# Optimization experiments

Hardware: AMD Instinct MI355X
Metric: run time of the kernel (lower is better)

## Reference

```python
import math
import jax, jax.numpy as jnp
from jax import lax
import numpy as np

D_MODEL = 1024
BATCH = 1
SEQ = 16384
DEPTH = 1

EPS = 1e-6
SSM_WIDTH = 512
SSM_GROUP = 16
SSM_GROUPS = SSM_WIDTH // SSM_GROUP
SSM_STATE = 64
DT_MIN = 1e-3
DT_MAX = 1e-1
NSA_HEADS = 8
NSA_KV_HEADS = 2
GQA_RATIO = NSA_HEADS // NSA_KV_HEADS
HEAD_DIM = 64
NSA_WIDTH = NSA_HEADS * HEAD_DIM
KV_WIDTH = NSA_KV_HEADS * HEAD_DIM
CMP_LEN = 32
CMP_STRIDE = 16
CMP_HIDDEN = 256
SLC_LEN = 64
N_SEL = 16
N_LOCAL = 2
WINDOW = 512
Q_BLOCK = 128
BIG = 1e4
REL_BUCKETS = 32
REL_MAX_DIST = 128
D_FF = -(-8 * D_MODEL // (3 * 256)) * 256

IN_SIZES = [SSM_WIDTH, NSA_WIDTH] + [KV_WIDTH] * 6 + [3 * NSA_HEADS, 2 * D_MODEL]
IN_COLS = sum(IN_SIZES)
IN_SPLITS = [int(v) for v in np.cumsum(IN_SIZES)[:-1]]


def rmsnorm(x, g):
    x32 = x.astype(jnp.float32)
    y = x32 * lax.rsqrt(jnp.mean(x32 * x32, axis=-1, keepdims=True) + EPS)
    return (y * g.astype(jnp.float32)).astype(x.dtype)


def masked_softmax(logits, mask):
    l = jnp.where(mask, logits.astype(jnp.float32), -1e30)
    m = jnp.max(l, axis=-1, keepdims=True)
    p = jnp.exp(l - m) * mask
    return p / jnp.maximum(jnp.sum(p, axis=-1, keepdims=True), 1e-30)


def t5_bucket(dist):
    n = jnp.maximum(dist, 0)
    max_exact = REL_BUCKETS // 2
    nf = jnp.maximum(n, 1).astype(jnp.float32)
    large = max_exact + (jnp.log(nf / max_exact) / math.log(REL_MAX_DIST / max_exact)
                         * (REL_BUCKETS - max_exact)).astype(jnp.int32)
    large = jnp.minimum(large, REL_BUCKETS - 1)
    return jnp.where(n < max_exact, n, large)


def head_bias(rel_bias, dist):
    b = rel_bias.astype(jnp.float32)[t5_bucket(dist)]
    b = b.reshape(dist.shape + (NSA_KV_HEADS, GQA_RATIO))
    return jnp.transpose(b, (2, 3, 0, 1))


def s5_mixer(u, a_re, a_im, log_dt, b_re, b_im, c_re, c_im, d, w_glu):
    bsz, s, _ = u.shape
    f32 = jnp.float32
    lam = lax.complex(a_re.astype(f32), a_im.astype(f32))
    dt = jnp.exp(log_dt.astype(f32))[:, None]
    lam_bar = jnp.exp(lam * dt)
    b = lax.complex(b_re.astype(f32), b_im.astype(f32))
    b_bar = ((lam_bar - 1.0) / lam)[..., None] * b
    c = lax.complex(c_re.astype(f32), c_im.astype(f32))
    ug = u.astype(f32).reshape(bsz, s, SSM_GROUPS, SSM_GROUP)
    bu = jnp.einsum("bsgc,gpc->bsgp", ug.astype(jnp.complex64), b_bar)
    a = jnp.broadcast_to(lam_bar, bu.shape)

    def combine(e1, e2):
        a1, x1 = e1
        a2, x2 = e2
        return a1 * a2, a2 * x1 + x2

    _, states = lax.associative_scan(combine, (a, bu), axis=1)
    y = jnp.einsum("bsgp,gcp->bsgc", states, c).real \
        + d.astype(f32).reshape(SSM_GROUPS, SSM_GROUP) * ug
    y = y.reshape(bsz, s, SSM_WIDTH).astype(u.dtype)
    z = jax.nn.gelu(y)
    return z * jax.nn.sigmoid(z @ w_glu)


def compress(k, pos, w1, w2):
    bsz, s = k.shape[0], k.shape[1]
    n_cmp = (s - CMP_LEN) // CMP_STRIDE + 1
    idx = np.arange(n_cmp)[:, None] * CMP_STRIDE + np.arange(CMP_LEN)[None, :]
    blocks = k[:, idx] + pos[None, None, :, None, :]
    blocks = jnp.transpose(blocks, (0, 1, 3, 2, 4)).reshape(bsz, n_cmp, NSA_KV_HEADS, CMP_LEN * HEAD_DIM)
    return jax.nn.gelu(blocks @ w1) @ w2


def nsa_mixer(q, kc, vc, ks, vs, kw, vw, gates, rel_bias):
    bsz, s = q.shape[0], q.shape[1]
    n_cmp = kc.shape[1]
    n_slc = s // SLC_LEN
    n_sel = min(N_SEL, n_slc)
    n_qblk = s // Q_BLOCK
    cmp_end = jnp.asarray(np.arange(n_cmp) * CMP_STRIDE + CMP_LEN - 1, dtype=jnp.int32)
    ratio = SLC_LEN // CMP_STRIDE
    front = CMP_LEN // CMP_STRIDE - 1
    w_ov = [float(v) for v in np.convolve(np.ones(ratio), np.ones(CMP_LEN // CMP_STRIDE))]
    back = ratio * n_slc + len(w_ov) - 1 - front - n_cmp
    ks_t = jnp.transpose(ks.reshape(bsz, n_slc, SLC_LEN, NSA_KV_HEADS, HEAD_DIM), (0, 3, 1, 2, 4))
    vs_t = jnp.transpose(vs.reshape(bsz, n_slc, SLC_LEN, NSA_KV_HEADS, HEAD_DIM), (0, 3, 1, 2, 4))
    pad_w = ((0, 0), (WINDOW, 0), (0, 0), (0, 0))
    kw_pad = jnp.pad(kw, pad_w)
    vw_pad = jnp.pad(vw, pad_w)
    tab_t = rel_bias.astype(jnp.float32).T.reshape(NSA_KV_HEADS, GQA_RATIO, REL_BUCKETS)
    bi = jnp.arange(bsz).reshape(bsz, 1, 1, 1)
    gi = jnp.arange(NSA_KV_HEADS).reshape(1, NSA_KV_HEADS, 1, 1)
    gi6 = jnp.arange(NSA_KV_HEADS).reshape(1, NSA_KV_HEADS, 1, 1, 1, 1)
    ri6 = jnp.arange(GQA_RATIO).reshape(1, 1, GQA_RATIO, 1, 1, 1)
    blk = jnp.arange(n_slc)

    def block(i):
        s0 = i * Q_BLOCK
        t = s0 + jnp.arange(Q_BLOCK)
        qb = lax.dynamic_slice_in_dim(q, s0, Q_BLOCK, axis=1)
        gb = lax.dynamic_slice_in_dim(gates, s0, Q_BLOCK, axis=1)
        dist_c = t[:, None] - cmp_end[None, :]
        logit_c = jnp.einsum("bqgrd,bngd->bgrqn", qb, kc) + head_bias(rel_bias, dist_c)
        p_c = masked_softmax(logit_c, dist_c >= 0)
        o_c = jnp.einsum("bgrqn,bngd->bqgrd", p_c.astype(vc.dtype), vc)
        imp = jnp.pad(p_c.sum(axis=2), ((0, 0), (0, 0), (0, 0), (front, back)))
        p_slc = sum(w_ov[o] * imp[..., o:o + ratio * n_slc:ratio] for o in range(len(w_ov)))
        cur = t // SLC_LEN
        valid = blk[None, :] <= cur[:, None]
        forced = valid & ((blk[None, :] == 0) | (blk[None, :] >= cur[:, None] - (N_LOCAL - 1)))
        score = jnp.where(forced, BIG, jnp.where(valid, p_slc, -BIG))
        _, sel = lax.top_k(score, n_sel)
        ks_g = ks_t[bi, gi, sel]
        vs_g = vs_t[bi, gi, sel]
        pos_s = sel[..., None] * SLC_LEN + jnp.arange(SLC_LEN)
        dist_s = t[None, None, :, None, None] - pos_s
        bias_s = tab_t[gi6, ri6, t5_bucket(dist_s)[:, :, None]]
        logit_s = jnp.einsum("bqgrd,bgqksd->bgrqks", qb, ks_g) + bias_s
        kflat = n_sel * SLC_LEN
        p_s = masked_softmax(logit_s.reshape(bsz, NSA_KV_HEADS, GQA_RATIO, Q_BLOCK, kflat),
                             (dist_s >= 0).reshape(bsz, NSA_KV_HEADS, 1, Q_BLOCK, kflat))
        o_s = jnp.einsum("bgrqk,bgqkd->bqgrd", p_s.astype(vs.dtype),
                         vs_g.reshape(bsz, NSA_KV_HEADS, Q_BLOCK, kflat, HEAD_DIM))
        kwb = lax.dynamic_slice_in_dim(kw_pad, s0, WINDOW + Q_BLOCK, axis=1)
        vwb = lax.dynamic_slice_in_dim(vw_pad, s0, WINDOW + Q_BLOCK, axis=1)
        pos_w = s0 - WINDOW + jnp.arange(WINDOW + Q_BLOCK)
        dist_w = t[:, None] - pos_w[None, :]
        mask_w = (dist_w >= 0) & (dist_w < WINDOW) & (pos_w[None, :] >= 0)
        logit_w = jnp.einsum("bqgrd,bkgd->bgrqk", qb, kwb) + head_bias(rel_bias, dist_w)
        p_w = masked_softmax(logit_w, mask_w)
        o_w = jnp.einsum("bgrqk,bkgd->bqgrd", p_w.astype(vw.dtype), vwb)
        o = gb[..., 0:1] * o_c + gb[..., 1:2] * o_s + gb[..., 2:3] * o_w
        return o.reshape(bsz, Q_BLOCK, NSA_WIDTH)

    out = lax.map(block, jnp.arange(n_qblk))
    return jnp.transpose(out, (1, 0, 2, 3)).reshape(bsz, s, NSA_WIDTH)


def setup_inputs(seed: int = 0) -> dict:
    key = jax.random.key(seed)
    ks = jax.random.split(key, 32)
    nrm = lambda k, shape, scale: jax.random.normal(k, shape, jnp.float32) * scale
    L = DEPTH
    n_idx = jnp.arange(SSM_STATE, dtype=jnp.float32)
    return {
        "x": nrm(ks[0], (BATCH, SEQ, D_MODEL), 1.0),
        "norm_mix_g": 1.0 + nrm(ks[1], (L, D_MODEL), 0.01),
        "w_in": nrm(ks[2], (L, D_MODEL, IN_COLS), D_MODEL ** -0.5),
        "ssm_a_re": -0.5 + nrm(ks[3], (L, SSM_GROUPS, SSM_STATE), 0.01),
        "ssm_a_im": math.pi * n_idx + nrm(ks[4], (L, SSM_GROUPS, SSM_STATE), 0.01),
        "ssm_log_dt": jax.random.uniform(ks[5], (L, SSM_GROUPS), jnp.float32,
                                         math.log(DT_MIN), math.log(DT_MAX)),
        "ssm_b_re": nrm(ks[6], (L, SSM_GROUPS, SSM_STATE, SSM_GROUP), (2 * SSM_GROUP) ** -0.5),
        "ssm_b_im": nrm(ks[7], (L, SSM_GROUPS, SSM_STATE, SSM_GROUP), (2 * SSM_GROUP) ** -0.5),
        "ssm_c_re": nrm(ks[8], (L, SSM_GROUPS, SSM_GROUP, SSM_STATE), SSM_STATE ** -0.5),
        "ssm_c_im": nrm(ks[9], (L, SSM_GROUPS, SSM_GROUP, SSM_STATE), SSM_STATE ** -0.5),
        "ssm_d": nrm(ks[10], (L, SSM_WIDTH), 1.0),
        "ssm_w_glu": nrm(ks[11], (L, SSM_WIDTH, SSM_WIDTH), SSM_WIDTH ** -0.5),
        "w_up_ssm": nrm(ks[12], (L, SSM_WIDTH, D_MODEL), SSM_WIDTH ** -0.5),
        "cmp_pos_k": nrm(ks[13], (L, CMP_LEN, HEAD_DIM), 0.1),
        "cmp_pos_v": nrm(ks[14], (L, CMP_LEN, HEAD_DIM), 0.1),
        "cmp_w1_k": nrm(ks[15], (L, CMP_LEN * HEAD_DIM, CMP_HIDDEN), (CMP_LEN * HEAD_DIM) ** -0.5),
        "cmp_w2_k": nrm(ks[16], (L, CMP_HIDDEN, HEAD_DIM), CMP_HIDDEN ** -0.5),
        "cmp_w1_v": nrm(ks[17], (L, CMP_LEN * HEAD_DIM, CMP_HIDDEN), (CMP_LEN * HEAD_DIM) ** -0.5),
        "cmp_w2_v": nrm(ks[18], (L, CMP_HIDDEN, HEAD_DIM), CMP_HIDDEN ** -0.5),
        "rel_bias": nrm(ks[19], (REL_BUCKETS, NSA_HEADS), 0.5),
        "w_up_nsa": nrm(ks[20], (L, NSA_WIDTH, D_MODEL), NSA_WIDTH ** -0.5),
        "w_out": nrm(ks[21], (L, D_MODEL, D_MODEL), D_MODEL ** -0.5),
        "norm_ffn_g": 1.0 + nrm(ks[22], (L, D_MODEL), 0.01),
        "w_ffn_gate": nrm(ks[23], (L, D_MODEL, D_FF), D_MODEL ** -0.5),
        "w_ffn_up": nrm(ks[24], (L, D_MODEL, D_FF), D_MODEL ** -0.5),
        "w_ffn_down": nrm(ks[25], (L, D_FF, D_MODEL), D_FF ** -0.5),
        "norm_final_g": 1.0 + nrm(ks[26], (D_MODEL,), 0.01),
    }


def reference(x, norm_mix_g, w_in, ssm_a_re, ssm_a_im, ssm_log_dt, ssm_b_re, ssm_b_im,
              ssm_c_re, ssm_c_im, ssm_d, ssm_w_glu, w_up_ssm, cmp_pos_k, cmp_pos_v,
              cmp_w1_k, cmp_w2_k, cmp_w1_v, cmp_w2_v, rel_bias, w_up_nsa, w_out,
              norm_ffn_g, w_ffn_gate, w_ffn_up, w_ffn_down, norm_final_g):
    bsz, s, _ = x.shape
    kv_shape = (bsz, s, NSA_KV_HEADS, HEAD_DIM)
    for l in range(DEPTH):
        h = rmsnorm(x, norm_mix_g[l])
# ... rest of the reference not shown
```

## Files before the change

kernel.hip:

```cpp
#include <hip/hip_runtime.h>
#include <hip/hip_cooperative_groups.h>
#include <cstdio>
#include <cstdint>
namespace cg = cooperative_groups;

#ifndef MK_N_LAUNCHES
#define MK_N_LAUNCHES 1
#endif

namespace pg8 {
#define PG8_LAS __attribute__((address_space(3)))
typedef unsigned short bf16_t;
typedef short bf16x8 __attribute__((ext_vector_type(8)));
typedef float f32x4 __attribute__((ext_vector_type(4)));
typedef unsigned u32x4 __attribute__((ext_vector_type(4)));
constexpr int BM = 256, BK = 64, HALF = 128, HTB = HALF * BK * 2, STAGE_BYTES = 8 * HTB, NXCD = 8, WGM = 8;

__host__ __device__ __forceinline__ int lds_byte(int r, int c) { const int st = (r >> 4) * 2 + (c >> 5), rr = r & 15, cc = c & 31, ob = rr * 64 + cc * 2; return st * 1024 + (ob ^ (((ob >> 9) & 1) << 5)); }
__host__ __device__ __forceinline__ void stage_rc(int b, int& R, int& C) { const int st = b / 1024, sb = b % 1024, swz = sb ^ (((sb >> 9) & 1) << 5); R = (st >> 1) * 16 + swz / 64; C = (st & 1) * 32 + (swz % 64) / 2; }
__host__ __device__ __forceinline__ int perm32(int rho) { const int n = rho >> 4, i = rho & 15; return 8 * (i >> 2) + 4 * n + (i & 3); }

struct Unit { int pm, pn, ks, seg; };
struct Gemm { const bf16_t* A; const bf16_t* Bt; int M, N, K, ld; const bf16_t* A2; const bf16_t* Bt2; };

// ... 521 lines not shown
            for (int p = 0; p < 16; ++p) a += posb[p * 256 + j];
            hb[j] = gelu_tanh(a); }
        LDS_WAIT();
#pragma unroll 8
        for (int j = 0; j < 256; ++j) o += hb[j] * w2s[j * 64 + lane];
    }
    if (kv == 0) ((bf16*)(F.ws + WS_KCB))[((size_t)g * 1024 + n) * 64 + lane] = (bf16)f2bf(o);
    else { const int grp = n >> 5, kk = n & 31, sx = kk >> 4, rem = kk & 15, hh = (rem >> 2) & 1, j = ((rem >> 3) << 2) | (rem & 3), d0 = lane >> 5, ln = hh * 32 + (lane & 31);
        ((bf16*)(F.ws + WS_VTC))[((((size_t)(g * 32 + grp) * 2 + d0) * 2 + sx) * 64 + ln) * 8 + j] = (bf16)f2bf(o); }
    LDS_WAIT();
}
__device__ __forceinline__ void vtw_item(const Frame& F, int g, int grp, LAS unsigned short* tl) {
    const int lane = F.lane, hi = lane >> 5; const bf16* V = (const bf16*)(F.ws + WS_KVH) + (size_t)(10 + g) * S * 64 + (size_t)32 * grp * 64;
#pragma unroll
    for (int e = 0; e < 4; ++e) ((LAS v4u*)tl)[lane + 64 * e] = ((const v4u*)V)[lane + 64 * e];
    LDS_WAIT();
#pragma unroll
    for (int d0 = 0; d0 < 2; ++d0)
#pragma unroll
        for (int sx = 0; sx < 2; ++sx) { unsigned w[4];
#pragma unroll
            for (int jj = 0; jj < 4; ++jj) { const unsigned a = tl[krow(sx, hi, 2 * jj) * 64 + 32 * d0 + (lane & 31)], b = tl[krow(sx, hi, 2 * jj + 1) * 64 + 32 * d0 + (lane & 31)]; w[jj] = a | (b << 16); }
            ((v4u*)(F.ws + WS_VTW))[(((size_t)(g * 512 + grp) * 2 + d0) * 2 + sx) * 64 + lane] = (v4u){w[0], w[1], w[2], w[3]}; }
    LDS_WAIT();
}
__device__ __forceinline__ int kap(int ks, int q, int j) { return 16 * (2 * ks + (j >> 2)) + 4 * q + (j & 3); }
__device__ __forceinline__ void vts_item(const Frame& F, int g, int blk, LAS unsigned short* tl) {
    const int lane = F.lane, q = lane >> 4; const bf16* V = (const bf16*)(F.ws + WS_KVH) + (size_t)(6 + g) * S * 64 + (size_t)64 * blk * 64;
#pragma unroll
    for (int e = 0; e < 8; ++e) ((LAS v4u*)tl)[lane + 64 * e] = ((const v4u*)V)[lane + 64 * e];
    LDS_WAIT();
#pragma unroll
    for (int dt = 0; dt < 4; ++dt)
#pragma unroll
        for (int ks = 0; ks < 2; ++ks) { unsigned w[4];
#pragma unroll
            for (int jj = 0; jj < 4; ++jj) { const unsigned a = tl[kap(ks, q, 2 * jj) * 64 + 16 * dt + (lane & 15)], b = tl[kap(ks, q, 2 * jj + 1) * 64 + 16 * dt + (lane & 15)]; w[jj] = a | (b << 16); }
            ((v4u*)(F.ws + WS_VTS))[(((size_t)(g * 256 + blk) * 4 + dt) * 2 + ks) * 64 + lane] = (v4u){w[0], w[1], w[2], w[3]}; }
    LDS_WAIT();
}

constexpr int AT_SC = 0;
constexpr int AT_SEL = 67584;
constexpr int AT_CNT = AT_SEL + 4096;
constexpr int AT_LIST = AT_CNT + 1024;
constexpr int AT_BT = AT_LIST + 32768;
constexpr int AT_PARK = AT_BT + 4096;
constexpr int AT_TILE = AT_PARK + 32768;
constexpr int AT_END = AT_TILE + 16384;
static_assert(AT_END <= LDS_BYTES - 64, "attention LDS map");
constexpr int PSLOTS = 832, PSLAB = 458752;
constexpr int PML_OFF = PSLOTS * 512;
constexpr int SCS = 264;

__device__ __forceinline__ bf16x8 pack8(float a0, float a1, float a2, float a3, float a4, float a5, float a6, float a7) {
    v4u w; w.x = cvt_pk_bf16(a0, a1); w.y = cvt_pk_bf16(a2, a3); w.z = cvt_pk_bf16(a4, a5); w.w = cvt_pk_bf16(a6, a7); return __builtin_bit_cast(bf16x8, w);
}
__device__ __forceinline__ float xmax32(float v) { auto r = __builtin_amdgcn_permlane32_swap(__float_as_uint(v), __float_as_uint(v), false, false); return fmaxf(__uint_as_float(r[0]), __uint_as_float(r[1])); }
__device__ __forceinline__ float xsum32(float v) { auto r = __builtin_amdgcn_permlane32_swap(__float_as_uint(v), __float_as_uint(v), false, false); return __uint_as_float(r[0]) + __uint_as_float(r[1]); }
__device__ __forceinline__ float xmax16(float v) { auto r = __builtin_amdgcn_permlane16_swap(__float_as_uint(v), __float_as_uint(v), false, false); return fmaxf(__uint_as_float(r[0]), __uint_as_float(r[1])); }
__device__ __forceinline__ float xsum16(float v) { auto r = __builtin_amdgcn_permlane16_swap(__float_as_uint(v), __float_as_uint(v), false, false); return __uint_as_float(r[0]) + __uint_as_float(r[1]); }
__device__ __forceinline__ float max16(const f32x16& a) {
    const float m0 = fmaxf(fmaxf(a[0], a[1]), fmaxf(a[2], a[3])), m1 = fmaxf(fmaxf(a[4], a[5]), fmaxf(a[6], a[7])), m2 = fmaxf(fmaxf(a[8], a[9]), fmaxf(a[10], a[11])), m3 = fmaxf(fmaxf(a[12], a[13]), fmaxf(a[14], a[15]));
    return fmaxf(fmaxf(m0, m1), fmaxf(m2, m3)); }
__device__ __forceinline__ float sum16(const f32x16& a) {
    const float s0 = (a[0] + a[1]) + (a[2] + a[3]), s1 = (a[4] + a[5]) + (a[6] + a[7]), s2 = (a[8] + a[9]) + (a[10] + a[11]), s3 = (a[12] + a[13]) + (a[14] + a[15]);
    return (s0 + s1) + (s2 + s3); }
__device__ __forceinline__ int fenc(float f) { int k = __float_as_int(f); return k ^ ((k >> 31) & 0x7fffffff); }
__device__ __forceinline__ float fdec(int k) { return __int_as_float(k ^ ((k >> 31) & 0x7fffffff)); }
#define MFMA32(a, b, c) __builtin_amdgcn_mfma_f32_32x32x16_bf16((a), (b), (c), 0, 0, 0)
#define MFMA16(a, b, c) __builtin_amdgcn_mfma_f32_16x16x32_bf16((a), (b), (c), 0, 0, 0)
#define DPPI(x, ctrl) __builtin_amdgcn_update_dpp(0, (x), (ctrl), 0xF, 0xF, false)

struct AttnPtrs { const bf16* Q; const bf16* KCB; const bf16x8* VTC; const bf16* KW; const bf16x8* VTW; const bf16* KS; const bf16x8* VTS; const bf16* GN; bf16* O; };

__device__ __forceinline__ void attn_stageA(const AttnPtrs& P, int lane, int wave, int tile0, int g, LAS unsigned char* lds) {
    const int hi = lane >> 5, c32 = lane & 31, ti = c32 >> 2, hr = c32 & 3, h = g * 4 + hr, t0 = tile0 + 8 * wave, t = t0 + ti;
    LAS float* scores = (LAS float*)(lds + AT_SC) + (8 * wave) * SCS; const LAS float* BT = (const LAS float*)(lds + AT_BT); LAS int* sel = (LAS int*)(lds + AT_SEL) + (8 * wave) * 16;
    for (int k = lane; k < 8 * SCS / 4; k += 64) ((LAS f32x4*)scores)[k] = (f32x4){0.f, 0.f, 0.f, 0.f};
    bf16x8 bq[4];
#pragma unroll
    for (int ks = 0; ks < 4; ++ks) bq[ks] = *(const bf16x8*)(P.Q + (size_t)t * 512 + h * 64 + 16 * ks + 8 * hi);
    const float cb = BT[h * 128 + 127];
    const float g0 = bf2f(P.GN[(size_t)t * 32 + h * 3 + 0]), g2 = bf2f(P.GN[(size_t)t * 32 + h * 3 + 2]);
    LDS_WAIT();
    const int tid = wave * 64 + lane; LAS unsigned char* tb = lds + AT_TILE;
    const int ldrow = tid >> 3, ldch = tid & 7; const unsigned stoff = (tid < 256) ? (unsigned)(ldrow * 128 + ((ldch ^ (ldrow & 7)) << 4)) : (unsigned)(8192 + (tid - 256) * 16);
    const unsigned kof = (unsigned)(c32 * 128), ksw = (unsigned)(c32 & 7);
#define KFRAG(buf, ks) (*(const LAS bf16x8*)(tb + (buf) * 4096 + kof + ((((ks) * 2 + hi) ^ ksw) << 4)))
#define VFRAG(buf, f) (*(const LAS bf16x8*)(tb + 8192 + (buf) * 4096 + ((f) * 64 + lane) * 16))
#define STAGE_LOAD(Kp, kmax, VTp, gmax, n0v) ((tid < 256) ? *(const v4u*)((Kp) + (size_t)min((n0v) + ldrow, (kmax)) * 64 + ldch * 8) : *(const v4u*)((VTp) + (size_t)min((n0v) >> 5, (gmax)) * 256 + (tid - 256)))
#define STAGE_WRITE(v, buf) (*(LAS v4u*)(tb + (buf) * 4096 + stoff) = (v))
#define PVACC(o0v, o1v, buf, a) do { const bf16x8 p0_ = pack8(a[0], a[1], a[2], a[3], a[4], a[5], a[6], a[7]), p1_ = pack8(a[8], a[9], a[10], a[11], a[12], a[13], a[14], a[15]); \
        o0v = MFMA32(VFRAG(buf, 0), p0_, o0v); o0v = MFMA32(VFRAG(buf, 1), p1_, o0v); o1v = MFMA32(VFRAG(buf, 2), p0_, o1v); o1v = MFMA32(VFRAG(buf, 3), p1_, o1v); } while (0)
    constexpr float SM_THR = 8.0f;
#define REF_EVENT(a, mref, started, d, fs) { const float tm_ = xmax32(max16(a)); const bool need_ = started ? (tm_ > SM_THR) : (tm_ > -1e29f); d = 0.f; fs = 1.f; \
        if (__any(need_)) { d = need_ ? tm_ : 0.f; fs = (need_ && started) ? __builtin_amdgcn_exp2f(-d) : 1.f; mref += d; started = started || need_; _Pragma("unroll") for (int r = 0; r < 16; ++r) a[r] -= d; } }
    const int ncb = (tile0 + 63 >= 31) ? min((tile0 + 63 - 31) / 16 + 1, NCMP) : 0, ntc = (ncb + 31) >> 5;
    const int nfar = (t0 >= 144) ? (t0 - 144) / 16 + 1 : 0;
#define CSCORE(a, buf, n0v, farv, refv) do { { const float ini_ = ((farv) ? cb : 0.f) - (refv); _Pragma("unroll") for (int r = 0; r < 16; ++r) a[r] = ini_; } \
        _Pragma("unroll") for (int ks = 0; ks < 4; ++ks) a = MFMA32(KFRAG(buf, ks), bq[ks], a); \
        if (!(farv)) { _Pragma("unroll") for (int r = 0; r < 16; ++r) { const int dist = t - (16 * ((n0v) + crow(r, hi)) + 31); const float bt = BT[h * 128 + min(max(dist, 0), 127)]; a[r] = dist >= 0 ? a[r] + bt : -1e30f; } } } while (0)
#define STAGE_PROLOGUE(Kp, kmax, VTp, gmax, nbase, ntl) v4u RA, RB; { RA = STAGE_LOAD(Kp, kmax, VTp, gmax, nbase); STAGE_WRITE(RA, 0); RB = STAGE_LOAD(Kp, kmax, VTp, gmax, (nbase) + 32 * min(1, (ntl) - 1)); __syncthreads(); }
    float mc = 0.f, lc = 0.f; bool stc = false;
    if (ntc > 0) {
        STAGE_PROLOGUE(P.KCB, 1023, P.VTC, 31, 0, ntc)
#define C1STEP(iv, BUF, RL, RW) { const int i = (iv); if (i >= ntc) break; const int n0 = 32 * i; RL = STAGE_LOAD(P.KCB, 1023, P.VTC, 31, 32 * min(i + 2, ntc - 1)); \
            const bool far = (n0 + 32 <= nfar); f32x16 a; CSCORE(a, BUF, n0, far, mc); \
            float d_, fs_; REF_EVENT(a, mc, stc, d_, fs_) lc *= fs_; \
            _Pragma("unroll") for (int r = 0; r < 16; ++r) a[r] = __builtin_amdgcn_exp2f(a[r]); \
            lc += xsum32(sum16(a)); STAGE_WRITE(RW, (BUF) ^ 1); __syncthreads(); }
        for (int ib = 0; ; ib += 2) { C1STEP(ib, 0, RA, RB) C1STEP(ib + 1, 1, RB, RA) }
#undef C1STEP
    }
    {   const float invl = 1.0f / fmaxf(lc, 1e-30f); f32x16 oc0 = {}, oc1 = {}; float carry = 0.f;
#define CIMP(a, n0v) do { float mq[4], cq[4]; \
            _Pragma("unroll") for (int qg = 0; qg < 4; ++qg) { float mv = (2.0f * (a[4 * qg] + a[4 * qg + 1] + a[4 * qg + 2]) + a[4 * qg + 3]) * invl, cv = a[4 * qg + 3] * invl; \
                mv += __int_as_float(DPPI(__float_as_int(mv), 0xB1)); mv += __int_as_float(DPPI(__float_as_int(mv), 0x4E)); \
                cv += __int_as_float(DPPI(__float_as_int(cv), 0xB1)); cv += __int_as_float(DPPI(__float_as_int(cv), 0x4E)); mq[qg] = mv; cq[qg] = cv; } \
            float oth[4]; \
            _Pragma("unroll") for (int qg = 0; qg < 4; ++qg) { auto rr = __builtin_amdgcn_permlane32_swap(__float_as_uint(cq[qg]), __float_as_uint(cq[qg]), false, false); oth[qg] = __uint_as_float(hi ? rr[0] : rr[1]); } \
            _Pragma("unroll") for (int qg = 0; qg < 4; ++qg) { const float tot = mq[qg] + (hi ? oth[qg] : (qg ? oth[qg - 1] : carry)); if (hr == 0) scores[ti * SCS + (((n0v) + 8 * qg + 4 * hi) >> 2)] = tot; } \
            carry = oth[3]; } while (0)
        if (ntc > 0) {
            STAGE_PROLOGUE(P.KCB, 1023, P.VTC, 31, 0, ntc)
#define C2STEP(iv, BUF, RL, RW) { const int i = (iv); if (i >= ntc) break; const int n0 = 32 * i; RL = STAGE_LOAD(P.KCB, 1023, P.VTC, 31, 32 * min(i + 2, ntc - 1)); \
                const bool far = (n0 + 32 <= nfar); f32x16 a; CSCORE(a, BUF, n0, far, mc); \
                _Pragma("unroll") for (int r = 0; r < 16; ++r) a[r] = __builtin_amdgcn_exp2f(a[r]); \
                CIMP(a, n0); PVACC(oc0, oc1, BUF, a); STAGE_WRITE(RW, (BUF) ^ 1); __syncthreads(); }
            for (int ib = 0; ; ib += 2) { C2STEP(ib, 0, RA, RB) C2STEP(ib + 1, 1, RB, RA) }
#undef C2STEP
            { const int jn = ntc * 8; if (jn < 256 && hi == 0 && hr == 0) scores[ti * SCS + jn] = carry; }
        }
#undef CIMP
        {   LAS unsigned char* park = lds + AT_PARK + (((8 * wave + ti) * 4 + hr) * 64) * 2;
            const float gs = g0 * invl;
#pragma unroll
            for (int d0 = 0; d0 < 2; ++d0)
#pragma unroll
                for (int r4 = 0; r4 < 4; ++r4) { const f32x16& Wd = d0 ? oc1 : oc0; const int dim = 32 * d0 + 8 * r4 + 4 * hi;
                    *(LAS unsigned long long*)(park + dim * 2) = (unsigned long long)cvt_pk_bf16(Wd[4 * r4] * gs, Wd[4 * r4 + 1] * gs) | ((unsigned long long)cvt_pk_bf16(Wd[4 * r4 + 2] * gs, Wd[4 * r4 + 3] * gs) << 32); } } }
#undef CSCORE
    {   float mw = 0.f, lw = 0.f; bool stw = false; f32x16 o0 = {}, o1 = {};
        const int nlo = max(t0 - 511, 0) & ~31, nhi = (t0 + 7) & ~31;
        const int nlb = max(tile0 - 511, 0) & ~31, ntw = (((tile0 + 63) & ~31) - nlb) / 32 + 1;
        STAGE_PROLOGUE(P.KW, S - 1, P.VTW, 511, nlb, ntw)
#define WSTEP(iv, BUF, RL, RW) { const int i = (iv); if (i >= ntw) break; const int n0 = nlb + 32 * i; RL = STAGE_LOAD(P.KW, S - 1, P.VTW, 511, nlb + 32 * min(i + 2, ntw - 1)); \
            if (n0 >= nlo && n0 <= nhi) { const bool mid = (n0 >= t0 - 504) && (n0 <= t0 - 144); \
                f32x16 a; { const float ini_ = (mid ? cb : 0.f) - mw; _Pragma("unroll") for (int r = 0; r < 16; ++r) a[r] = ini_; } \
                _Pragma("unroll") for (int ks = 0; ks < 4; ++ks) a = MFMA32(KFRAG(BUF, ks), bq[ks], a); \
                if (!mid) { _Pragma("unroll") for (int r = 0; r < 16; ++r) { const int dist = t - (n0 + crow(r, hi)); const float bt = BT[h * 128 + min(max(dist, 0), 127)]; a[r] = (dist >= 0 && dist < 512) ? a[r] + bt : -1e30f; } } \
                float d_, fs_; REF_EVENT(a, mw, stw, d_, fs_) if (fs_ != 1.f || d_ != 0.f) { lw *= fs_; o0 = o0 * fs_; o1 = o1 * fs_; } \
                _Pragma("unroll") for (int r = 0; r < 16; ++r) a[r] = __builtin_amdgcn_exp2f(a[r]); \
                lw += xsum32(sum16(a)); PVACC(o0, o1, BUF, a); } \
            STAGE_WRITE(RW, (BUF) ^ 1); __syncthreads(); }
        for (int ib = 0; ; ib += 2) { WSTEP(ib, 0, RA, RB) WSTEP(ib + 1, 1, RB, RA) }
#undef WSTEP
        const float sc = g2 / fmaxf(lw, 1e-30f);
        LAS unsigned char* park = lds + AT_PARK + (((8 * wave + ti) * 4 + hr) * 64) * 2;
#pragma unroll
        for (int d0 = 0; d0 < 2; ++d0)
#pragma unroll
            for (int r4 = 0; r4 < 4; ++r4) { const f32x16& Od = d0 ? o1 : o0; const int dim = 32 * d0 + 8 * r4 + 4 * hi; const unsigned long long w = *(const LAS unsigned long long*)(park + dim * 2); const unsigned lo = (unsigned)w, hw = (unsigned)(w >> 32);
                *(LAS unsigned long long*)(park + dim * 2) = (unsigned long long)cvt_pk_bf16(bflo(lo) + Od[4 * r4] * sc, bfhi(lo) + Od[4 * r4 + 1] * sc) | ((unsigned long long)cvt_pk_bf16(bflo(hw) + Od[4 * r4 + 2] * sc, bfhi(hw) + Od[4 * r4 + 3] * sc) << 32); } }
#undef REF_EVENT
#undef STAGE_PROLOGUE
#undef PVACC
#undef KFRAG
#undef VFRAG
#undef STAGE_LOAD
#undef STAGE_WRITE
    LDS_WAIT();
    {   const int cur = tile0 >> 6, i = lane >> 3, s8 = lane & 7;
        if (cur + 1 <= 16) { for (int e = lane; e < 8 * 16; e += 64) sel[e] = e & 15; }
        else {
            float sv[32];
#pragma unroll
            for (int k = 0; k < 32; ++k) { const int j = s8 + 8 * k; sv[k] = (j >= 1 && j <= cur - 2) ? scores[i * SCS + j] : -3e38f; }
            if (s8 == 0) { sel[i * 16 + 0] = 0; sel[i * 16 + 1] = cur - 1; sel[i * 16 + 2] = cur; }
            for (int it = 3; it < 16; ++it) {
                float bv = sv[0]; int bj = s8;
#pragma unroll
                for (int k = 1; k < 32; ++k) if (sv[k] > bv) { bv = sv[k]; bj = s8 + 8 * k; }
#define SEL_STEP(ctrl) { const float ov = __int_as_float(DPPI(__float_as_int(bv), ctrl)); const int oj = DPPI(bj, ctrl); if (ov > bv || (ov == bv && oj < bj)) { bv = ov; bj = oj; } }
                SEL_STEP(0xB1) SEL_STEP(0x4E) SEL_STEP(0x141)
#undef SEL_STEP
                if (s8 == 0) sel[i * 16 + it] = bj;
#pragma unroll
                for (int k = 0; k < 32; ++k) if (bj == s8 + 8 * k) sv[k] = -3e38f;
            }
        }
    }
}

__device__ __forceinline__ void s_scores(const bf16x8 (&kf)[8], const bf16x8 q0, const bf16x8 q1, bool cst, float cbs, const LAS float* BT, int hs, int tt, int j, int q, f32x4 (&sa)[4]) {
#pragma unroll
    for (int mt = 0; mt < 4; ++mt) { const float ini = cst ? cbs : 0.f; sa[mt] = (f32x4){ini, ini, ini, ini}; sa[mt] = MFMA16(kf[mt * 2], q0, sa[mt]); sa[mt] = MFMA16(kf[mt * 2 + 1], q1, sa[mt]); }
    if (!cst) {
#pragma unroll
        for (int mt = 0; mt < 4; ++mt)
#pragma unroll
            for (int r = 0; r < 4; ++r) { const int dist = tt - (64 * j + 16 * mt + 4 * q + r); const float bt = BT[hs * 128 + min(max(dist, 0), 127)]; sa[mt][r] = dist >= 0 ? sa[mt][r] + bt : -1e30f; } }
}
template <bool MASKED> __device__ __forceinline__ void s_softmax(f32x4 (&sa)[4], float& tm, float& ls) {
    tm = sa[0][0];
#pragma unroll
    for (int mt = 0; mt < 4; ++mt)
#pragma unroll
        for (int r = 0; r < 4; ++r) tm = fmaxf(tm, sa[mt][r]);
    tm = xmax32(xmax16(tm)); ls = 0.f;
#pragma unroll
    for (int mt = 0; mt < 4; ++mt)
#pragma unroll
        for (int r = 0; r < 4; ++r) { const float e = __builtin_amdgcn_exp2f(sa[mt][r] - tm); sa[mt][r] = (!MASKED || sa[mt][r] > -1e29f) ? e : 0.f; ls += sa[mt][r]; }
    ls = xsum32(xsum16(ls));
}
__device__ __forceinline__ void load_kf(const AttnPtrs& P, int lane, int j, bf16x8 (&kf)[8]) {
    const bf16* kp = P.KS + (size_t)(64 * j + (lane & 15)) * 64 + 8 * (lane >> 4);
#pragma unroll
    for (int mt = 0; mt < 4; ++mt) { kf[mt * 2] = *(const bf16x8*)(kp + (size_t)mt * 16 * 64); kf[mt * 2 + 1] = *(const bf16x8*)(kp + (size_t)mt * 16 * 64 + 32); }
}
__device__ __forceinline__ void load_vf(const AttnPtrs& P, int lane, int j, bf16x8 (&vf)[8]) {
    const bf16x8* vt = P.VTS + (size_t)j * 8 * 64 + lane;
#pragma unroll
    for (int e = 0; e < 8; ++e) vf[e] = vt[e * 64];
}
__device__ __forceinline__ void attn_stageB(const AttnPtrs& P, int lane, int wave, int tile0, int g, LAS unsigned char* lds, unsigned char* slab) {
    const int T = tile0 >> 6, c = lane & 15, q = lane >> 4, hd = c & 3, hs = g * 4 + hd;
    if (T <= 15) return;
    const LAS unsigned* cnt = (const LAS unsigned*)(lds + AT_CNT); const LAS unsigned short* list = (const LAS unsigned short*)(lds + AT_LIST); const LAS float* BT = (const LAS float*)(lds + AT_BT);
    const float cbs = BT[hs * 128 + 127];
#define NEXT_BLK(jv, nv) do { nv = 0; for (jv += 8; jv <= T - 2; jv += 8) { nv = (int)__builtin_amdgcn_readfirstlane((int)cnt[jv]); if (nv > 0) break; } } while (0)
    int jc = 1 + wave - 8, nc = 0; NEXT_BLK(jc, nc); if (jc > T - 2) return;
    int jn = jc, nn = 0; NEXT_BLK(jn, nn);
    bf16x8 kf[8], vf[8], kn[8];
    load_kf(P, lane, jc, kf); load_vf(P, lane, jc, vf);
    load_kf(P, lane, min(jn, T - 2), kn);
    int ch = 0;
    int sl; bool valid; bf16x8 q0, q1;
    { const int sidx = (c >> 2); valid = sidx < nc; sl = (int)list[jc * 64 + (valid ? sidx : 0)]; const int tt = tile0 + sl / 13;
      q0 = *(const bf16x8*)(P.Q + (size_t)tt * 512 + hs * 64 + 8 * q); q1 = *(const bf16x8*)(P.Q + (size_t)tt * 512 + hs * 64 + 32 + 8 * q); }
#pragma unroll 1
    for (;;) {
        const bool same = (ch + 1) * 4 < nc; const bool more = same || (jn <= T - 2);
        const int jx = same ? jc : min(jn, T - 2), chx = same ? ch + 1 : 0, nx = same ? nc : nn;
        int sln; bool validn; bf16x8 q0n, q1n;
        { const int sidx = 4 * chx + (c >> 2); validn = sidx < nx; sln = (int)list[jx * 64 + (validn ? sidx : 0)]; const int tt = tile0 + sln / 13;
          q0n = *(const bf16x8*)(P.Q + (size_t)tt * 512 + hs * 64 + 8 * q); q1n = *(const bf16x8*)(P.Q + (size_t)tt * 512 + hs * 64 + 32 + 8 * q); }
        {   const int tt = tile0 + sl / 13; const bool cst = (jc <= T - 3);
            f32x4 sa[4]; s_scores(kf, q0, q1, cst, cbs, BT, hs, tt, jc, q, sa);
            float tm, ls; s_softmax<false>(sa, tm, ls);
            const bf16x8 p0 = pack8(sa[0][0], sa[0][1], sa[0][2], sa[0][3], sa[1][0], sa[1][1], sa[1][2], sa[1][3]), p1 = pack8(sa[2][0], sa[2][1], sa[2][2], sa[2][3], sa[3][0], sa[3][1], sa[3][2], sa[3][3]);
            unsigned char* po = slab + ((size_t)(sl * 4 + hd) * 64 + 16 * q) * 2;
            unsigned pw[8];
#pragma unroll
            for (int dt = 0; dt < 4; ++dt) { f32x4 oa = {0.f, 0.f, 0.f, 0.f}; oa = MFMA16(vf[dt * 2], p0, oa); oa = MFMA16(vf[dt * 2 + 1], p1, oa); pw[2 * dt] = cvt_pk_bf16(oa[0], oa[1]); pw[2 * dt + 1] = cvt_pk_bf16(oa[2], oa[3]); }
            if (valid) { *(v4u*)po = (v4u){pw[0], pw[1], pw[2], pw[3]}; *(v4u*)(po + 16) = (v4u){pw[4], pw[5], pw[6], pw[7]}; }
            if (valid && q == 0) *(f32x2*)(slab + PML_OFF + (size_t)(sl * 4 + hd) * 8) = (f32x2){tm, ls}; }
        if (!more) break;
        if (!same) {
#pragma unroll
            for (int e = 0; e < 8; ++e) kf[e] = kn[e];
            jc = jn; nc = nn; load_vf(P, lane, jc, vf); NEXT_BLK(jn, nn);
            load_kf(P, lane, min(jn, T - 2), kn); }
        ch = chx; sl = sln; valid = validn; q0 = q0n; q1 = q1n;
    }
#undef NEXT_BLK
}
struct SState { float M, L; f32x4 O[4]; };
__device__ __forceinline__ void s_merge(SState& st, float m, float l, const f32x4 (&o)[4]) {
    const float mn = fmaxf(st.M, m), a0 = __builtin_amdgcn_exp2f(st.M - mn), a1 = __builtin_amdgcn_exp2f(m - mn);
    st.L = st.L * a0 + l * a1; st.M = mn;
#pragma unroll
    for (int dt = 0; dt < 4; ++dt) st.O[dt] = st.O[dt] * a0 + o[dt] * a1;
}
__device__ __forceinline__ void attn_stageC_forced(const AttnPtrs& P, int lane, int wave, int tile0, int g, LAS unsigned char* lds, SState (&st)[2]) {
    const int T = tile0 >> 6, c = lane & 15, q = lane >> 4, hd = c & 3, hs = g * 4 + hd; const LAS float* BT = (const LAS float*)(lds + AT_BT); const float cbs = BT[hs * 128 + 127];
    bf16x8 q0[2], q1[2];
#pragma unroll
    for (int k = 0; k < 2; ++k) { const int tt = tile0 + 8 * wave + 4 * k + (c >> 2); q0[k] = *(const bf16x8*)(P.Q + (size_t)tt * 512 + hs * 64 + 8 * q); q1[k] = *(const bf16x8*)(P.Q + (size_t)tt * 512 + hs * 64 + 32 + 8 * q);
        st[k].M = -1e30f; st[k].L = 0.f;
#pragma unroll
        for (int dt = 0; dt < 4; ++dt) st[k].O[dt] = (f32x4){0.f, 0.f, 0.f, 0.f}; }
    const int nf = T <= 15 ? T + 1 : 3;
    auto fblk = [&](int it) -> int { return T <= 15 ? it : (it == 0 ? 0 : (it == 1 ? T - 1 : T)); };
    bf16x8 kf[8], vf[8]; load_kf(P, lane, fblk(0), kf); load_vf(P, lane, fblk(0), vf);
#pragma unroll 1
    for (int it = 0; it < nf; ++it) { const int j = fblk(it);
        bf16x8 kn[8]; load_kf(P, lane, fblk(min(it + 1, nf - 1)), kn);
        const bool cst = (j <= T - 3);
#pragma unroll
        for (int k = 0; k < 2; ++k) { const int tt = tile0 + 8 * wave + 4 * k + (c >> 2);
            f32x4 sa[4]; s_scores(kf, q0[k], q1[k], cst, cbs, BT, hs, tt, j, q, sa);
            float tm, ls; s_softmax<true>(sa, tm, ls);
            const bf16x8 p0 = pack8(sa[0][0], sa[0][1], sa[0][2], sa[0][3], sa[1][0], sa[1][1], sa[1][2], sa[1][3]), p1 = pack8(sa[2][0], sa[2][1], sa[2][2], sa[2][3], sa[3][0], sa[3][1], sa[3][2], sa[3][3]);
            f32x4 ob[4];
#pragma unroll
            for (int dt = 0; dt < 4; ++dt) { ob[dt] = (f32x4){0.f, 0.f, 0.f, 0.f}; ob[dt] = MFMA16(vf[dt * 2], p0, ob[dt]); ob[dt] = MFMA16(vf[dt * 2 + 1], p1, ob[dt]); }
            s_merge(st[k], tm, ls, ob); }
#pragma unroll
        for (int e = 0; e < 8; ++e) kf[e] = kn[e];
        if (it + 1 < nf) load_vf(P, lane, fblk(it + 1), vf);
    }
}
__device__ __forceinline__ void attn_stageC_merge(const AttnPtrs& P, int lane, int wave, int tile0, int g, LAS unsigned char* lds, const unsigned char* slab, SState (&st)[2]) {
    const int T = tile0 >> 6, c = lane & 15, q = lane >> 4, hd = c & 3, hs = g * 4 + hd;
#pragma unroll
    for (int k = 0; k < 2; ++k) { const int tok = 8 * wave + 4 * k + (c >> 2), tt = tile0 + tok;
        if (T > 15) {
#pragma unroll
            for (int b0 = 0; b0 < 13; b0 += 7) {
                f32x2 mlv[7]; v4u ow[7][2];
#pragma unroll
                for (int bb = 0; bb < 7; ++bb) if (b0 + bb < 13) { const int sl = tok * 13 + b0 + bb;
                    mlv[bb] = *(const f32x2*)(slab + PML_OFF + (size_t)(sl * 4 + hd) * 8);
                    const unsigned char* po = slab + ((size_t)(sl * 4 + hd) * 64 + 16 * q) * 2; ow[bb][0] = *(const v4u*)po; ow[bb][1] = *(const v4u*)(po + 16); }
#pragma unroll
                for (int bb = 0; bb < 7; ++bb) if (b0 + bb < 13) { f32x4 ob[4];
                    ob[0] = (f32x4){bflo(ow[bb][0].x), bfhi(ow[bb][0].x), bflo(ow[bb][0].y), bfhi(ow[bb][0].y)}; ob[1] = (f32x4){bflo(ow[bb][0].z), bfhi(ow[bb][0].z), bflo(ow[bb][0].w), bfhi(ow[bb][0].w)};
                    ob[2] = (f32x4){bflo(ow[bb][1].x), bfhi(ow[bb][1].x), bflo(ow[bb][1].y), bfhi(ow[bb][1].y)}; ob[3] = (f32x4){bflo(ow[bb][1].z), bfhi(ow[bb][1].z), bflo(ow[bb][1].w), bfhi(ow[bb][1].w)};
                    s_merge(st[k], mlv[bb].x, mlv[bb].y, ob); } } }
        const float g1 = bf2f(P.GN[(size_t)tt * 32 + hs * 3 + 1]) / fmaxf(st[k].L, 1e-30f);
        LAS unsigned char* park = lds + AT_PARK + ((tok * 4 + hd) * 64 + 4 * q) * 2;
#pragma unroll
        for (int dt = 0; dt < 4; ++dt) { const unsigned long long w = *(const LAS unsigned long long*)(park + dt * 32); const unsigned lo = (unsigned)w, hw = (unsigned)(w >> 32);
            const unsigned o0 = cvt_pk_bf16(bflo(lo) + g1 * st[k].O[dt][0], bfhi(lo) + g1 * st[k].O[dt][1]), o1 = cvt_pk_bf16(bflo(hw) + g1 * st[k].O[dt][2], bfhi(hw) + g1 * st[k].O[dt][3]);
            *(LAS unsigned long long*)(park + dt * 32) = (unsigned long long)o0 | ((unsigned long long)o1 << 32); } }
    LDS_WAIT();
#pragma unroll
    for (int e = 0; e < 4; ++e) { const int idx = lane + 64 * e, tokl = idx >> 5, piece = idx & 31;
        *(v4u*)((unsigned char*)P.O + (size_t)(tile0 + 8 * wave + tokl) * 1024 + g * 512 + piece * 16) = *(const LAS v4u*)(lds + AT_PARK + (8 * wave + tokl) * 512 + piece * 16); }
    LDS_WAIT();
}
__device__ __forceinline__ void attn_tile(const Frame& F, unsigned char* ws, int tile, int g, unsigned soff) {
    int lane = F.lane; asm volatile("" : "+v"(lane));
    const int wave = F.wave, tile0 = tile * 64, T = tile; LAS unsigned char* lds = F.lds;
    if (F.tid < 256) ((LAS unsigned*)(lds + AT_CNT))[F.tid] = 0u;
    AttnPtrs P;
    {   const bf16* KVH = (const bf16*)(ws + WS_KVH);
        P.Q = (const bf16*)(ws + WS_Q); P.KCB = (const bf16*)(ws + WS_KCB) + (size_t)g * 1024 * 64; P.VTC = (const bf16x8*)(ws + WS_VTC) + (size_t)g * 32 * 4 * 64;
        P.KW = KVH + (size_t)(8 + g) * S * 64; P.VTW = (const bf16x8*)(ws + WS_VTW) + (size_t)g * 512 * 4 * 64; P.GN = (const bf16*)(ws + WS_GN);
        P.KS = nullptr; P.VTS = nullptr; P.O = nullptr; }
    attn_stageA(P, lane, wave, tile0, g, lds);
    __syncthreads();
    unsigned char* ws2 = ws;
    {   const bf16* KVH = (const bf16*)(ws2 + WS_KVH);
        P.Q = (const bf16*)(ws2 + WS_Q); P.KS = KVH + (size_t)(4 + g) * S * 64; P.VTS = (const bf16x8*)(ws2 + WS_VTS) + (size_t)g * 256 * 8 * 64; P.GN = (const bf16*)(ws2 + WS_GN); P.O = (bf16*)(ws2 + WS_O);
        P.KCB = nullptr; P.VTC = nullptr; P.KW = nullptr; P.VTW = nullptr; }
    unsigned char* slab = ((blockIdx.x < 128) ? (unsigned char*)F.out : ws2 + WS_PSLAB) + soff;
    if (T > 15) {
        LAS unsigned* cnt = (LAS unsigned*)(lds + AT_CNT); LAS unsigned short* list = (LAS unsigned short*)(lds + AT_LIST); const LAS int* sel = (const LAS int*)(lds + AT_SEL);
        const int tok = F.tid >> 3;
#pragma unroll
        for (int e = 0; e < 2; ++e) { const int b = (F.tid & 7) * 2 + e;
            if (b >= 3) { const int j = sel[tok * 16 + b]; const unsigned pos = __hip_atomic_fetch_add(&cnt[j], 1u, __ATOMIC_RELAXED, __HIP_MEMORY_SCOPE_WORKGROUP); list[j * 64 + pos] = (unsigned short)(tok * 13 + b - 3); } }
        __syncthreads(); }
    attn_stageB(P, lane, wave, tile0, g, lds, slab);
    SState st[2];
    attn_stageC_forced(P, lane, wave, tile0, g, lds, st);
    asm volatile("s_waitcnt vmcnt(0)" ::: "memory");
    __syncthreads();
    __builtin_amdgcn_fence(__ATOMIC_ACQUIRE, "agent");
    attn_stageC_merge(P, lane, wave, tile0, g, lds, slab, st);
    __syncthreads();
}

#define XB_TMO      128
#define XB_XCNT(j)  (256  + 64 * (j))
#define XB_XSUB(j)  (1280 + 64 * (j))
#define XB_XGEN(j)  (2304 + 64 * (j))
#define XB_TOP      3328
#define XB_TOPGEN   3392
#define XCD_BAR_WORDS 3456
#define XB_SPIN_CAP (1u << 22)
__device__ __forceinline__ unsigned xb_ld(unsigned* p)              { return __hip_atomic_load(p, __ATOMIC_RELAXED, __HIP_MEMORY_SCOPE_AGENT); }
__device__ __forceinline__ unsigned xb_add(unsigned* p, unsigned v) { return __hip_atomic_fetch_add(p, v, __ATOMIC_RELAXED, __HIP_MEMORY_SCOPE_AGENT); }
__device__ __forceinline__ unsigned xb_xcc_id() { return (unsigned)__builtin_amdgcn_s_getreg((3 << 11) | 20) & 0xFu; }
#define XB_SPIN(cond, bar) do { unsigned _sp = 0; while (cond) { __builtin_amdgcn_s_sleep(1); \
    if ((++_sp & 255u) == 0u) { if (xb_ld(&(bar)[XB_TMO])) break; if (_sp > XB_SPIN_CAP) { atomicAdd(&(bar)[XB_TMO], 1u); break; } } } } while (0)
struct XcdBarrier { unsigned* bar; unsigned x; volatile LAS unsigned* st; };
__device__ __forceinline__ XcdBarrier xcd_barrier_post(unsigned* bar, volatile LAS unsigned* st) {
    XcdBarrier b; b.bar = bar; b.x = xb_xcc_id(); b.st = st;
    if (threadIdx.x == 0) (void)xb_add(&bar[XB_XCNT(b.x)], 1u);
    return b;
}
__device__ __forceinline__ void xcd_barrier_complete(unsigned* bar, unsigned x, unsigned& nloc, unsigned& nx) {
    const unsigned G = gridDim.x * gridDim.y * gridDim.z;
    unsigned sum, cnt, mine, sp = 0u;
    for (;;) {
        sum = 0u; cnt = 0u; mine = 0u;
#pragma unroll
        for (unsigned j = 0; j < 16; ++j) { const unsigned c = xb_ld(&bar[XB_XCNT(j)]); sum += c; cnt += (c > 0u) ? 1u : 0u; mine = (j == x) ? c : mine; }
        if (sum == G) break;
        __builtin_amdgcn_s_sleep(1);
        if ((++sp & 255u) == 0u) { if (xb_ld(&bar[XB_TMO])) break; if (sp > XB_SPIN_CAP) { atomicAdd(&bar[XB_TMO], 1u); break; } }
    }
    nloc = mine > 0u ? mine : 1u; nx = cnt > 0u ? cnt : 1u;
}
__device__ __forceinline__ void xcd_barrier(const XcdBarrier& b) {
    asm volatile("s_waitcnt vmcnt(0)" ::: "memory");
    __syncthreads();
    if (threadIdx.x == 0) {
        unsigned* bar = b.bar;
        __builtin_amdgcn_s_waitcnt(0);
        unsigned nloc = b.st[0], nx = b.st[1];
        if (nloc == 0u) { xcd_barrier_complete(bar, b.x, nloc, nx); b.st[0] = nloc; b.st[1] = nx; }
        const unsigned old = xb_add(&bar[XB_XSUB(b.x)], 1u);
        const unsigned gen = old / nloc;
// ... 141 lines not shown
```

Baseline: 1.089 ms.

## Dynamically schedule selection blocks, stage Q in LDS, precompute window bias row

Stage B no longer assigns selected KV blocks to waves round-robin. Waves now grab blocks through a workgroup atomic counter (cnt[0]) and double-buffer the K/V fragments of the next grabbed block. Per-token Q rows for the tile are staged into swizzled LDS before stage B, so the chunk loop reads Q from LDS instead of global memory. The window branch reads a precomputed per-head bias/mask row from LDS instead of computing bucketed bias per element after the MFMA. This is meant to balance load across waves and cut global and ALU overhead, at the cost of more registers and LDS reuse of the list/score regions, which risks aliasing (XR overlaps the list region written later, and cnt[0] is used as a counter while slot 0 may hold a count).

```diff
diff --git a/kernel.hip b/kernel.hip
--- a/kernel.hip
+++ b/kernel.hip
@@ -597,6 +597,7 @@
 constexpr int PSLOTS = 832, PSLAB = 458752;
 constexpr int PML_OFF = PSLOTS * 512;
 constexpr int SCS = 264;
+constexpr int XRN = 624;
 
 __device__ __forceinline__ bf16x8 pack8(float a0, float a1, float a2, float a3, float a4, float a5, float a6, float a7) {
     v4u w; w.x = cvt_pk_bf16(a0, a1); w.y = cvt_pk_bf16(a2, a3); w.z = cvt_pk_bf16(a4, a5); w.w = cvt_pk_bf16(a6, a7); return __builtin_bit_cast(bf16x8, w);
@@ -628,6 +629,8 @@
     for (int ks = 0; ks < 4; ++ks) bq[ks] = *(const bf16x8*)(P.Q + (size_t)t * 512 + h * 64 + 16 * ks + 8 * hi);
     const float cb = BT[h * 128 + 127];
     const float g0 = bf2f(P.GN[(size_t)t * 32 + h * 3 + 0]), g2 = bf2f(P.GN[(size_t)t * 32 + h * 3 + 2]);
+    {   LAS float* XR = (LAS float*)(lds + AT_LIST);
+        for (int i = wave * 64 + lane; i < 4 * XRN; i += NWAVES * 64) { const int hh = i / XRN, d = 575 - (i - hh * XRN); XR[i] = (d < 0 || d >= 512) ? -1e30f : BT[(g * 4 + hh) * 128 + min(d, 127)]; } }
     LDS_WAIT();
     const int tid = wave * 64 + lane; LAS unsigned char* tb = lds + AT_TILE;
     const int ldrow = tid >> 3, ldch = tid & 7; const unsigned stoff = (tid < 256) ? (unsigned)(ldrow * 128 + ((ldch ^ (ldrow & 7)) << 4)) : (unsigned)(8192 + (tid - 256) * 16);
@@ -689,12 +692,13 @@
     {   float mw = 0.f, lw = 0.f; bool stw = false; f32x16 o0 = {}, o1 = {};
         const int nlo = max(t0 - 511, 0) & ~31, nhi = (t0 + 7) & ~31;
         const int nlb = max(tile0 - 511, 0) & ~31, ntw = (((tile0 + 63) & ~31) - nlb) / 32 + 1;
+        const LAS float* xrb = (const LAS float*)(lds + AT_LIST) + hr * XRN + (575 - ti + 4 * hi);
         STAGE_PROLOGUE(P.KW, S - 1, P.VTW, 511, nlb, ntw)
 #define WSTEP(iv, BUF, RL, RW) { const int i = (iv); if (i >= ntw) break; const int n0 = nlb + 32 * i; RL = STAGE_LOAD(P.KW, S - 1, P.VTW, 511, nlb + 32 * min(i + 2, ntw - 1)); \
             if (n0 >= nlo && n0 <= nhi) { const bool mid = (n0 >= t0 - 504) && (n0 <= t0 - 144); \
-                f32x16 a; { const float ini_ = (mid ? cb : 0.f) - mw; _Pragma("unroll") for (int r = 0; r < 16; ++r) a[r] = ini_; } \
+                f32x16 a; if (mid) { const float ini_ = cb - mw; _Pragma("unroll") for (int r = 0; r < 16; ++r) a[r] = ini_; } \
+                else { const LAS float* xr_ = xrb + (n0 - t0); _Pragma("unroll") for (int r = 0; r < 16; ++r) a[r] = xr_[(r & 3) + 8 * (r >> 2)] - mw; } \
                 _Pragma("unroll") for (int ks = 0; ks < 4; ++ks) a = MFMA32(KFRAG(BUF, ks), bq[ks], a); \
-                if (!mid) { _Pragma("unroll") for (int r = 0; r < 16; ++r) { const int dist = t - (n0 + crow(r, hi)); const float bt = BT[h * 128 + min(max(dist, 0), 127)]; a[r] = (dist >= 0 && dist < 512) ? a[r] + bt : -1e30f; } } \
                 float d_, fs_; REF_EVENT(a, mw, stw, d_, fs_) if (fs_ != 1.f || d_ != 0.f) { lw *= fs_; o0 = o0 * fs_; o1 = o1 * fs_; } \
                 _Pragma("unroll") for (int r = 0; r < 16; ++r) a[r] = __builtin_amdgcn_exp2f(a[r]); \
                 lw += xsum32(sum16(a)); PVACC(o0, o1, BUF, a); } \
@@ -770,47 +774,45 @@
 #pragma unroll
     for (int e = 0; e < 8; ++e) vf[e] = vt[e * 64];
 }
+__device__ __forceinline__ void s_chunk(const bf16x8 (&kf)[8], const bf16x8 (&vf)[8], int j, int ch, int n, bool cst, float cbs, const LAS float* BT, const LAS unsigned short* list,
+                                        const LAS unsigned char* qt, unsigned char* slab, int tile0, int c, int q, int hd, int hs) {
+    const int sidx = 4 * ch + (c >> 2); const bool valid = sidx < n; const int sl = (int)list[j * 64 + (valid ? sidx : 0)]; const int tokl = sl / 13, r = tokl * 4 + hd;
+    const LAS unsigned char* qr = qt + r * 128; const bf16x8 q0 = *(const LAS bf16x8*)(qr + ((q ^ (r & 7)) << 4)), q1 = *(const LAS bf16x8*)(qr + (((q + 4) ^ (r & 7)) << 4));
+    f32x4 sa[4]; s_scores(kf, q0, q1, cst, cbs, BT, hs, tile0 + tokl, j, q, sa);
+    float tm, ls; s_softmax<false>(sa, tm, ls);
+    const bf16x8 p0 = pack8(sa[0][0], sa[0][1], sa[0][2], sa[0][3], sa[1][0], sa[1][1], sa[1][2], sa[1][3]), p1 = pack8(sa[2][0], sa[2][1], sa[2][2], sa[2][3], sa[3][0], sa[3][1], sa[3][2], sa[3][3]);
+    unsigned char* po = slab + ((size_t)(sl * 4 + hd) * 64 + 16 * q) * 2;
+    unsigned pw[8];
+#pragma unroll
+    for (int dt = 0; dt < 4; ++dt) { f32x4 oa = {0.f, 0.f, 0.f, 0.f}; oa = MFMA16(vf[dt * 2], p0, oa); oa = MFMA16(vf[dt * 2 + 1], p1, oa); pw[2 * dt] = cvt_pk_bf16(oa[0], oa[1]); pw[2 * dt + 1] = cvt_pk_bf16(oa[2], oa[3]); }
+    if (valid) { *(v4u*)po = (v4u){pw[0], pw[1], pw[2], pw[3]}; *(v4u*)(po + 16) = (v4u){pw[4], pw[5], pw[6], pw[7]}; }
+    if (valid && q == 0) *(f32x2*)(slab + PML_OFF + (size_t)(sl * 4 + hd) * 8) = (f32x2){tm, ls};
+}
 __device__ __forceinline__ void attn_stageB(const AttnPtrs& P, int lane, int wave, int tile0, int g, LAS unsigned char* lds, unsigned char* slab) {
     const int T = tile0 >> 6, c = lane & 15, q = lane >> 4, hd = c & 3, hs = g * 4 + hd;
     if (T <= 15) return;
-    const LAS unsigned* cnt = (const LAS unsigned*)(lds + AT_CNT); const LAS unsigned short* list = (const LAS unsigned short*)(lds + AT_LIST); const LAS float* BT = (const LAS float*)(lds + AT_BT);
+    LAS unsigned* cnt = (LAS unsigned*)(lds + AT_CNT); const LAS unsigned short* list = (const LAS unsigned short*)(lds + AT_LIST); const LAS float* BT = (const LAS float*)(lds + AT_BT);
+    const LAS unsigned char* qt = lds + AT_SC;
     const float cbs = BT[hs * 128 + 127];
-#define NEXT_BLK(jv, nv) do { nv = 0; for (jv += 8; jv <= T - 2; jv += 8) { nv = (int)__builtin_amdgcn_readfirstlane((int)cnt[jv]); if (nv > 0) break; } } while (0)
-    int jc = 1 + wave - 8, nc = 0; NEXT_BLK(jc, nc); if (jc > T - 2) return;
-    int jn = jc, nn = 0; NEXT_BLK(jn, nn);
-    bf16x8 kf[8], vf[8], kn[8];
-    load_kf(P, lane, jc, kf); load_vf(P, lane, jc, vf);
-    load_kf(P, lane, min(jn, T - 2), kn);
-    int ch = 0;
-    int sl; bool valid; bf16x8 q0, q1;
-    { const int sidx = (c >> 2); valid = sidx < nc; sl = (int)list[jc * 64 + (valid ? sidx : 0)]; const int tt = tile0 + sl / 13;
-      q0 = *(const bf16x8*)(P.Q + (size_t)tt * 512 + hs * 64 + 8 * q); q1 = *(const bf16x8*)(P.Q + (size_t)tt * 512 + hs * 64 + 32 + 8 * q); }
-#pragma unroll 1
-    for (;;) {
-        const bool same = (ch + 1) * 4 < nc; const bool more = same || (jn <= T - 2);
-        const int jx = same ? jc : min(jn, T - 2), chx = same ? ch + 1 : 0, nx = same ? nc : nn;
-        int sln; bool validn; bf16x8 q0n, q1n;
-        { const int sidx = 4 * chx + (c >> 2); validn = sidx < nx; sln = (int)list[jx * 64 + (validn ? sidx : 0)]; const int tt = tile0 + sln / 13;
-          q0n = *(const bf16x8*)(P.Q + (size_t)tt * 512 + hs * 64 + 8 * q); q1n = *(const bf16x8*)(P.Q + (size_t)tt * 512 + hs * 64 + 32 + 8 * q); }
-        {   const int tt = tile0 + sl / 13; const bool cst = (jc <= T - 3);
-            f32x4 sa[4]; s_scores(kf, q0, q1, cst, cbs, BT, hs, tt, jc, q, sa);
-            float tm, ls; s_softmax<false>(sa, tm, ls);
-            const bf16x8 p0 = pack8(sa[0][0], sa[0][1], sa[0][2], sa[0][3], sa[1][0], sa[1][1], sa[1][2], sa[1][3]), p1 = pack8(sa[2][0], sa[2][1], sa[2][2], sa[2][3], sa[3][0], sa[3][1], sa[3][2], sa[3][3]);
-            unsigned char* po = slab + ((size_t)(sl * 4 + hd) * 64 + 16 * q) * 2;
-            unsigned pw[8];
-#pragma unroll
-            for (int dt = 0; dt < 4; ++dt) { f32x4 oa = {0.f, 0.f, 0.f, 0.f}; oa = MFMA16(vf[dt * 2], p0, oa); oa = MFMA16(vf[dt * 2 + 1], p1, oa); pw[2 * dt] = cvt_pk_bf16(oa[0], oa[1]); pw[2 * dt + 1] = cvt_pk_bf16(oa[2], oa[3]); }
-            if (valid) { *(v4u*)po = (v4u){pw[0], pw[1], pw[2], pw[3]}; *(v4u*)(po + 16) = (v4u){pw[4], pw[5], pw[6], pw[7]}; }
-            if (valid && q == 0) *(f32x2*)(slab + PML_OFF + (size_t)(sl * 4 + hd) * 8) = (f32x2){tm, ls}; }
-        if (!more) break;
-        if (!same) {
-#pragma unroll
-            for (int e = 0; e < 8; ++e) kf[e] = kn[e];
-            jc = jn; nc = nn; load_vf(P, lane, jc, vf); NEXT_BLK(jn, nn);
-            load_kf(P, lane, min(jn, T - 2), kn); }
-        ch = chx; sl = sln; valid = validn; q0 = q0n; q1 = q1n;
-    }
-#undef NEXT_BLK
+#define GRAB_ISSUE(tv) { tv = 0; if (lane == 0) tv = (int)__hip_atomic_fetch_add(&cnt[0], 1u, __ATOMIC_RELAXED, __HIP_MEMORY_SCOPE_WORKGROUP); }
+#define GRAB_TAKE(tv, jv, nv) { jv = (int)__builtin_amdgcn_readfirstlane(tv) + 1; nv = 0; if (jv <= T - 2) nv = (int)__builtin_amdgcn_readfirstlane((int)cnt[jv]); }
+    bf16x8 KA[8], VA[8], KB[8], VB[8];
+    int jc, nc, jn, nn;
+    { int t0_, t1_; GRAB_ISSUE(t0_) GRAB_ISSUE(t1_) GRAB_TAKE(t0_, jc, nc) if (jc > T - 2) return; GRAB_TAKE(t1_, jn, nn) }
+    load_kf(P, lane, jc, KA); load_vf(P, lane, jc, VA);
+    load_kf(P, lane, min(jn, T - 2), KB); load_vf(P, lane, min(jn, T - 2), VB);
+#define BSTEP(KX, VX) { int t2_; GRAB_ISSUE(t2_) \
+        { const bool cst = (jc <= T - 3);        \
+          if (nc > 0) s_chunk(KX, VX, jc, 0, nc, cst, cbs, BT, list, qt, slab, tile0, c, q, hd, hs); \
+          if (nc > 4) s_chunk(KX, VX, jc, 1, nc, cst, cbs, BT, list, qt, slab, tile0, c, q, hd, hs); \
+          if (nc > 8) { _Pragma("unroll 1") for (int ch = 2; 4 * ch < nc; ++ch) s_chunk(KX, VX, jc, ch, nc, cst, cbs, BT, list, qt, slab, tile0, c, q, hd, hs); } } \
+        int j2_, n2_; GRAB_TAKE(t2_, j2_, n2_) \
+        load_kf(P, lane, min(j2_, T - 2), KX); load_vf(P, lane, min(j2_, T - 2), VX); \
+        jc = jn; nc = nn; jn = j2_; nn = n2_; }
+    do { BSTEP(KA, VA) BSTEP(KB, VB) } while (jc <= T - 2);
+#undef BSTEP
+#undef GRAB_ISSUE
+#undef GRAB_TAKE
 }
 struct SState { float M, L; f32x4 O[4]; };
 __device__ __forceinline__ void s_merge(SState& st, float m, float l, const f32x4 (&o)[4]) {
@@ -896,9 +898,14 @@
     if (T > 15) {
         LAS unsigned* cnt = (LAS unsigned*)(lds + AT_CNT); LAS unsigned short* list = (LAS unsigned short*)(lds + AT_LIST); const LAS int* sel = (const LAS int*)(lds + AT_SEL);
         const int tok = F.tid >> 3;
+        v4u qv[4];
+#pragma unroll
+        for (int e = 0; e < 4; ++e) { const int idx = F.tid + 512 * e, row = idx >> 3, piece = idx & 7; qv[e] = *(const v4u*)((const unsigned char*)P.Q + (size_t)(tile0 + (row >> 2)) * 1024 + g * 512 + (row & 3) * 128 + piece * 16); }
 #pragma unroll
         for (int e = 0; e < 2; ++e) { const int b = (F.tid & 7) * 2 + e;
             if (b >= 3) { const int j = sel[tok * 16 + b]; const unsigned pos = __hip_atomic_fetch_add(&cnt[j], 1u, __ATOMIC_RELAXED, __HIP_MEMORY_SCOPE_WORKGROUP); list[j * 64 + pos] = (unsigned short)(tok * 13 + b - 3); } }
+#pragma unroll
+        for (int e = 0; e < 4; ++e) { const int idx = F.tid + 512 * e, row = idx >> 3, piece = idx & 7; *(LAS v4u*)(lds + AT_SC + row * 128 + ((piece ^ (row & 7)) << 4)) = qv[e]; }
         __syncthreads(); }
     attn_stageB(P, lane, wave, tile0, g, lds, slab);
     SState st[2];
```

Measured after the change: 1.050 ms. 1.04x faster.
